# Kernel tuning notes

Measured on AMD Instinct MI355X. Metric: run time of the kernel, lower is better.

The kernel has to match this reference:

```python
import math
import jax, jax.numpy as jnp
from jax import lax

D_MODEL = 1024
BATCH = 2
SEQ = 8192
DEPTH = 1
DEC_BATCH = 4
DEC_SEQ = 8192

ATT_HEADS = 8
HEAD_DIM = 64
ATT_WIDTH = ATT_HEADS * HEAD_DIM
SSM_WIDTH = D_MODEL - ATT_WIDTH
SSM_GROUP_CH = 16
SSM_GROUPS = SSM_WIDTH // SSM_GROUP_CH
SSM_STATE = 64
MIX_WIDTH = ATT_WIDTH + SSM_WIDTH
IN_COLS = 3 * ATT_WIDTH + SSM_WIDTH
D_FF = 4 * D_MODEL
PLE_DIM = 256
NUM_BUCKETS = 32
REL_MAX_DISTANCE = 1024
DIL_WINDOWS = (128, 512, 2048)
DIL_RATES = (1, 4, 16)
DT_MIN = 0.001
DT_MAX = 0.1
RMS_EPS = 1e-6
NEG_INF = -1e30


def rms_norm(x, g):
    x32 = x.astype(jnp.float32)
    y = x32 * lax.rsqrt(jnp.mean(x32 * x32, axis=-1, keepdims=True) + RMS_EPS)
    return (y * g.astype(jnp.float32)).astype(x.dtype)


def t5_bucket(rel):
    half = NUM_BUCKETS // 2
    n = -rel
    ret = jnp.where(n < 0, half, 0)
    n = jnp.abs(n)
    max_exact = half // 2
    nf = jnp.maximum(n, 1).astype(jnp.float32)
    large = max_exact + (jnp.log(nf / max_exact) / math.log(REL_MAX_DISTANCE / max_exact)
                         * (half - max_exact)).astype(jnp.int32)
    large = jnp.minimum(large, half - 1)
    return ret + jnp.where(n < max_exact, n, large)


def dilated_branch(q, k, v, rel_bias, window, dilation):
    Bn, S, H, E = q.shape
    radius = window // (2 * dilation)
    blk = radius
    L = S // dilation
    nb = -(-L // blk)
    Lp = nb * blk

    def split(t):
        return t.reshape(Bn, L, dilation, H, E)

    qb = jnp.pad(split(q), ((0, 0), (0, Lp - L), (0, 0), (0, 0), (0, 0))).reshape(Bn, nb, blk, dilation, H, E)

    def windows(t):
        tp = jnp.pad(split(t), ((0, 0), (blk, Lp - L + blk), (0, 0), (0, 0), (0, 0)))
        tp = tp.reshape(Bn, nb + 2, blk, dilation, H, E)
        return jnp.concatenate([tp[:, :-2], tp[:, 1:-1], tp[:, 2:]], axis=2)

    kw = windows(k)
    vw = windows(v)
    offset = jnp.arange(3 * blk)[None, :] - blk - jnp.arange(blk)[:, None]
    key_m = (jnp.arange(nb)[:, None] - 1) * blk + jnp.arange(3 * blk)[None, :]
    mask = (jnp.abs(offset) <= radius)[None] & ((key_m >= 0) & (key_m < L))[:, None, :]
    bias = rel_bias[t5_bucket(offset * dilation)].astype(jnp.float32).transpose(2, 0, 1)
    s = jnp.einsum('bnqrhe,bnkrhe->bnrhqk', qb, kw) * (HEAD_DIM ** -0.5) + bias
    s = jnp.where(mask[None, :, None, None], s, NEG_INF)
    m = jnp.max(s, axis=-1, keepdims=True)
    pr = jnp.exp(s - m)
    den = jnp.sum(pr, axis=-1)
    o = jnp.einsum('bnrhqk,bnkrhe->bnqrhe', pr, vw) / den.transpose(0, 1, 4, 2, 3)[..., None]
    lse = (m[..., 0] + jnp.log(den)).transpose(0, 1, 4, 2, 3)
    o = o.reshape(Bn, Lp, dilation, H, E)[:, :L].reshape(Bn, S, H, E)
    lse = lse.reshape(Bn, Lp, dilation, H)[:, :L].reshape(Bn, S, H)
    return o, lse


def attention_mixer(q, k, v, rel_bias):
    Bn, S, _ = q.shape
    q = q.astype(jnp.float32).reshape(Bn, S, ATT_HEADS, HEAD_DIM)
    k = k.astype(jnp.float32).reshape(Bn, S, ATT_HEADS, HEAD_DIM)
    v = v.astype(jnp.float32).reshape(Bn, S, ATT_HEADS, HEAD_DIM)
    outs, lses = [], []
    for w, d in zip(DIL_WINDOWS, DIL_RATES):
        o, l = dilated_branch(q, k, v, rel_bias, w, d)
        outs.append(o)
        lses.append(l)
    wts = jax.nn.softmax(jnp.stack(lses, axis=0), axis=0)
    o = jnp.sum(wts[..., None] * jnp.stack(outs, axis=0), axis=0)
    return o.reshape(Bn, S, ATT_WIDTH)


def _complex_affine_combine(e1, e2):
    a1r, a1i, b1r, b1i = e1
    a2r, a2i, b2r, b2i = e2
    return (a2r * a1r - a2i * a1i,
            a2r * a1i + a2i * a1r,
            a2r * b1r - a2i * b1i + b2r,
            a2r * b1i + a2i * b1r + b2i)


def ssm_direction(u, a_re, a_im, log_dt, b_re, b_im, c_re, c_im, reverse):
    f32 = jnp.float32
    a_re = a_re.astype(f32)
    a_im = a_im.astype(f32)
    dt = jnp.exp(log_dt.astype(f32))[:, None]
    mag = jnp.exp(a_re * dt)
    ab_re = mag * jnp.cos(a_im * dt)
    ab_im = mag * jnp.sin(a_im * dt)
    inv = 1.0 / (a_re * a_re + a_im * a_im)
    f_re = ((ab_re - 1.0) * a_re + ab_im * a_im) * inv
    f_im = (ab_im * a_re - (ab_re - 1.0) * a_im) * inv
    b_re = b_re.astype(f32)
    b_im = b_im.astype(f32)
    bb_re = f_re[..., None] * b_re - f_im[..., None] * b_im
    bb_im = f_re[..., None] * b_im + f_im[..., None] * b_re
    bu_re = jnp.einsum('bsgh,gnh->bsgn', u, bb_re)
    bu_im = jnp.einsum('bsgh,gnh->bsgn', u, bb_im)
    elems = (jnp.broadcast_to(ab_re, bu_re.shape), jnp.broadcast_to(ab_im, bu_re.shape), bu_re, bu_im)
    _, _, h_re, h_im = lax.associative_scan(_complex_affine_combine, elems, reverse=reverse, axis=1)
    return (jnp.einsum('bsgn,ghn->bsgh', h_re, c_re.astype(f32))
            - jnp.einsum('bsgn,ghn->bsgh', h_im, c_im.astype(f32)))


def ssm_mixer(u, a_re, a_im, log_dt, b_re, b_im, c_re, c_im, d, w_glu, b_glu):
    Bn, S, _ = u.shape
    u32 = u.astype(jnp.float32).reshape(Bn, S, SSM_GROUPS, SSM_GROUP_CH)
    y = d.astype(jnp.float32) * u32
    for direction in range(2):
        y = y + ssm_direction(u32, a_re[direction], a_im[direction], log_dt[direction],
                              b_re[direction], b_im[direction], c_re[direction], c_im[direction],
                              reverse=(direction == 1))
    g = jax.nn.gelu(y.reshape(Bn, S, SSM_WIDTH))
    out = g * jax.nn.sigmoid(g @ w_glu.astype(jnp.float32) + b_glu.astype(jnp.float32))
    return out


def encoder_layer(h, p_i, rel_bias, g_mix, w_in, a_re, a_im, log_dt, b_re, b_im, c_re, c_im, d,
                  w_glu, b_glu, g_att_out, g_ssm_out, w_out, g_mlp, w_mlp1, w_mlp2,
                  g_ple, w_ple_gate, w_ple_proj):
    a = rms_norm(h, g_mix)
    z = a @ w_in
    q = z[..., :ATT_WIDTH]
    k = z[..., ATT_WIDTH:2 * ATT_WIDTH]
    v = z[..., 2 * ATT_WIDTH:3 * ATT_WIDTH]
    u = z[..., 3 * ATT_WIDTH:]
    att = attention_mixer(q, k, v, rel_bias).astype(h.dtype)
    ssm = ssm_mixer(u, a_re, a_im, log_dt, b_re, b_im, c_re, c_im, d, w_glu, b_glu).astype(h.dtype)
    mix = jnp.concatenate([rms_norm(att, g_att_out), rms_norm(ssm, g_ssm_out)], axis=-1)
    h = h + mix @ w_out
    f = rms_norm(h, g_mlp)
    h = h + jnp.square(jax.nn.relu(f @ w_mlp1)) @ w_mlp2
    e = rms_norm(h, g_ple)
    h = h + jax.nn.sigmoid(e @ w_ple_gate) * (p_i @ w_ple_proj)
    return h


def encoder_trunk(x, p, weights):
    (rel_bias, g_mix, w_in, ssm_a_re, ssm_a_im, ssm_log_dt, ssm_b_re, ssm_b_im, ssm_c_re, ssm_c_im,
     ssm_d, w_glu, b_glu, g_att_out, g_ssm_out, w_out, g_mlp, w_mlp1, w_mlp2, g_ple, w_ple_gate,
     w_ple_proj, g_final) = weights
    h = x
    for i in range(DEPTH):
        h = encoder_layer(h, p[i], rel_bias, g_mix[i], w_in[i], ssm_a_re[i], ssm_a_im[i], ssm_log_dt[i],
                          ssm_b_re[i], ssm_b_im[i], ssm_c_re[i], ssm_c_im[i], ssm_d[i], w_glu[i], b_glu[i],
                          g_att_out[i], g_ssm_out[i], w_out[i], g_mlp[i], w_mlp1[i], w_mlp2[i],
                          g_ple[i], w_ple_gate[i], w_ple_proj[i])
    return rms_norm(h, g_final)


def setup_inputs(seed: int = 0) -> dict:
    key = jax.random.key(seed)
    ks = jax.random.split(key, 32)
    f32 = jnp.float32

    def nrm(k, shape, s):
        return jax.random.normal(k, shape, f32) * s

    G, N, HC = SSM_GROUPS, SSM_STATE, SSM_GROUP_CH
    n_idx = jnp.arange(N, dtype=f32)
    return {
        'x_prompt': nrm(ks[0], (BATCH, SEQ, D_MODEL), 1.0),
        'x_sample': nrm(ks[1], (DEC_BATCH, DEC_SEQ, D_MODEL), 1.0),
        'p_prompt': nrm(ks[2], (DEPTH, BATCH, SEQ, PLE_DIM), 1.0),
        'p_sample': nrm(ks[3], (DEPTH, DEC_BATCH, DEC_SEQ, PLE_DIM), 1.0),
        'rel_bias': nrm(ks[4], (NUM_BUCKETS, ATT_HEADS), 0.5),
        'g_mix': 1.0 + nrm(ks[5], (DEPTH, D_MODEL), 0.02),
        'w_in': nrm(ks[6], (DEPTH, D_MODEL, IN_COLS), D_MODEL ** -0.5),
        'ssm_a_re': -0.5 + nrm(ks[7], (DEPTH, 2, G, N), 0.01),
        'ssm_a_im': math.pi * n_idx + nrm(ks[8], (DEPTH, 2, G, N), 0.01),
        'ssm_log_dt': jax.random.uniform(ks[9], (DEPTH, 2, G), f32, math.log(DT_MIN), math.log(DT_MAX)),
        'ssm_b_re': nrm(ks[10], (DEPTH, 2, G, N, HC), (2 * HC) ** -0.5),
        'ssm_b_im': nrm(ks[11], (DEPTH, 2, G, N, HC), (2 * HC) ** -0.5),
        'ssm_c_re': nrm(ks[12], (DEPTH, 2, G, HC, N), N ** -0.5),
        'ssm_c_im': nrm(ks[13], (DEPTH, 2, G, HC, N), N ** -0.5),
        'ssm_d': nrm(ks[14], (DEPTH, G, HC), 0.5),
        'w_glu': nrm(ks[15], (DEPTH, SSM_WIDTH, SSM_WIDTH), SSM_WIDTH ** -0.5),
        'b_glu': nrm(ks[16], (DEPTH, SSM_WIDTH), 0.02),
        'g_att_out': 1.0 + nrm(ks[17], (DEPTH, ATT_WIDTH), 0.02),
        'g_ssm_out': 1.0 + nrm(ks[18], (DEPTH, SSM_WIDTH), 0.02),
        'w_out': nrm(ks[19], (DEPTH, MIX_WIDTH, D_MODEL), MIX_WIDTH ** -0.5),
        'g_mlp': 1.0 + nrm(ks[20], (DEPTH, D_MODEL), 0.02),
        'w_mlp1': nrm(ks[21], (DEPTH, D_MODEL, D_FF), D_MODEL ** -0.5),
        'w_mlp2': nrm(ks[22], (DEPTH, D_FF, D_MODEL), D_FF ** -0.5),
        'g_ple': 1.0 + nrm(ks[23], (DEPTH, D_MODEL), 0.02),
        'w_ple_gate': nrm(ks[24], (DEPTH, D_MODEL, D_MODEL), D_MODEL ** -0.5),
        'w_ple_proj': nrm(ks[25], (DEPTH, PLE_DIM, D_MODEL), PLE_DIM ** -0.5),
        'g_final': 1.0 + nrm(ks[26], (D_MODEL,), 0.02),
    }


def reference(x_prompt, x_sample, p_prompt, p_sample, rel_bias, g_mix, w_in, ssm_a_re, ssm_a_im, ssm_log_dt,
              ssm_b_re, ssm_b_im, ssm_c_re, ssm_c_im, ssm_d, w_glu, b_glu, g_att_out, g_ssm_out, w_out,
              g_mlp, w_mlp1, w_mlp2, g_ple, w_ple_gate, w_ple_proj, g_final):
    weights = (rel_bias, g_mix, w_in, ssm_a_re, ssm_a_im, ssm_log_dt, ssm_b_re, ssm_b_im, ssm_c_re, ssm_c_im,
               ssm_d, w_glu, b_glu, g_att_out, g_ssm_out, w_out, g_mlp, w_mlp1, w_mlp2, g_ple, w_ple_gate,
               w_ple_proj, g_final)
    y_prompt = encoder_trunk(x_prompt, p_prompt, weights)
    y_sample = encoder_trunk(x_sample, p_sample, weights)
    return (y_prompt, y_sample)
```

## Files before the change

### kernel.hip

```cpp
#include <hip/hip_runtime.h>
#include <hip/hip_cooperative_groups.h>
namespace cg = cooperative_groups;
#include <cstdio>
#include <cstdint>
#include <cmath>

typedef unsigned short bf16_t;
typedef short bf16x8 __attribute__((ext_vector_type(8)));
typedef float f32x4 __attribute__((ext_vector_type(4)));
typedef unsigned u32x2 __attribute__((ext_vector_type(2)));
typedef unsigned u32x4 __attribute__((ext_vector_type(4)));

constexpr int NT = 49152, SEQ = 8192, NSEQ = 6, NPROMPT = 16384;
constexpr int D = 1024, DFF = 4096, PLE = 256, INC = 2048, AW = 512, SW = 512;
constexpr int NH = 8, HD = 64, NG = 32, GC = 16, NS = 64;
constexpr int TCH = 16, NCHT = NT / TCH  , NCHS = SEQ / TCH  ;
constexpr float EPS = 1e-6f;
constexpr float LOG2E = 1.4426950408889634f;
constexpr float C2 = 0.125f * LOG2E;

constexpr size_t MiB = 1u << 20;
constexpr size_t WS_BIAS = 0;
constexpr size_t WS_PW = 64 * 1024;
constexpr size_t WS_BB = 1 * MiB;
// ... 418 lines not shown
struct EpiMlp2 {
    static constexpr bool PERM = true, AFTER_DRAIN = false; __device__ static bool zero_after(const pg8::Unit&) { return true; }
    const bf16_t* H1B; bf16_t* H2B; float* SSQ2;
    __device__ __forceinline__ void operator()(AccT& acc, const pg8::Unit& u, int wr, int wc, int fr, int fq) const {
        EPI_ROWS( float sq = 0.f;
            EPI_COLS( f32x4 h0, h1; unpack8(*(const u32x4*)(H1B + (size_t)row * D + col), h0, h1); const f32x4 o0 = h0 + v0, o1 = h1 + v1;
                sq += sumsq4(o0) + sumsq4(o1); *(u32x4*)(H2B + (size_t)row * D + col) = pack8(o0, o1); )
            sq = red_fq(sq); if (fq == 0) SSQ2[(size_t)row * 16 + u.pn * 4 + wc] = sq; )
    }
};
struct EpiPP {
    static constexpr bool PERM = true, AFTER_DRAIN = false; __device__ static bool zero_after(const pg8::Unit&) { return true; }
    bf16_t* PP;
    __device__ __forceinline__ void operator()(AccT& acc, const pg8::Unit& u, int wr, int wc, int fr, int fq) const {
        EPI_ROWS( EPI_COLS( *(u32x4*)(PP + (size_t)row * D + col) = pack8(v0, v1); ) )
    }
};
struct EpiGate {
    static constexpr bool PERM = true, AFTER_DRAIN = false; __device__ static bool zero_after(const pg8::Unit&) { return true; }
    const float* SSQ2; const bf16_t* H2B; const bf16_t* PP; float* H3F;
    __device__ __forceinline__ void operator()(AccT& acc, const pg8::Unit& u, int wr, int wc, int fr, int fq) const {
        EPI_ROWS( const float rs = 1.0f / sqrtf(sum16f(SSQ2 + (size_t)row * 16) * (1.0f / D) + EPS);
            EPI_COLS( f32x4 h0, h1, p0, p1; unpack8(*(const u32x4*)(H2B + (size_t)row * D + col), h0, h1); unpack8(*(const u32x4*)(PP + (size_t)row * D + col), p0, p1);
                f32x4 o0, o1; o0.x = h0.x + sigm(v0.x * rs) * p0.x; o0.y = h0.y + sigm(v0.y * rs) * p0.y; o0.z = h0.z + sigm(v0.z * rs) * p0.z; o0.w = h0.w + sigm(v0.w * rs) * p0.w;
                o1.x = h1.x + sigm(v1.x * rs) * p1.x; o1.y = h1.y + sigm(v1.y * rs) * p1.y; o1.z = h1.z + sigm(v1.z * rs) * p1.z; o1.w = h1.w + sigm(v1.w * rs) * p1.w;
                *(f32x4*)(H3F + (size_t)row * D + col) = o0; *(f32x4*)(H3F + (size_t)row * D + col + 4) = o1; ) )
    }
};

__device__ __forceinline__ void ph_final(const float* __restrict__ H3F, const float* __restrict__ gf, float* __restrict__ out) {
    const int tidf = tid_fresh(), lane = tidf & 63;
    const f32x4* g4 = (const f32x4*)gf + lane;
    for (int row0 = (blockIdx.x * 8 + (tidf >> 6)) * 4; row0 < NT; row0 += gridDim.x * 32) {
        f32x4 v[4][4];
#pragma unroll
        for (int r = 0; r < 4; ++r) { const f32x4* xr = (const f32x4*)(H3F + (size_t)(row0 + r) * D) + lane;
#pragma unroll
            for (int j = 0; j < 4; ++j) v[r][j] = xr[64 * j]; }
#pragma unroll
        for (int r = 0; r < 4; ++r) { float s = 0.f;
#pragma unroll
            for (int j = 0; j < 4; ++j) s += sumsq4(v[r][j]);
            s = wave_sum(s); const float rs = 1.0f / sqrtf(s * (1.0f / D) + EPS);
            f32x4* o = (f32x4*)(out + (size_t)(row0 + r) * D) + lane;
#pragma unroll
            for (int j = 0; j < 4; ++j) o[64 * j] = v[r][j] * rs * g4[64 * j]; }
    }
}

typedef float f32x16 __attribute__((ext_vector_type(16)));
typedef short v4i16_t __attribute__((ext_vector_type(4)));
typedef float f32x2_t __attribute__((ext_vector_type(2))); typedef __bf16 bf16x2_t __attribute__((ext_vector_type(2)));
__device__ __forceinline__ unsigned cvtpk_s(float lo, float hi) { f32x2_t v = {lo, hi}; bf16x2_t b = __builtin_convertvector(v, bf16x2_t); return __builtin_bit_cast(unsigned, b); }
constexpr int ATT_CT_BYTES = 3 * 5 * 4 * 64 * 16;
constexpr int ATT_KV_OFF = ATT_CT_BYTES, ATT_KV_BYTES = 8192, ATT_LDS = ATT_KV_OFF + 8 * ATT_KV_BYTES;
static_assert(ATT_LDS <= 131072, "attention LDS fits the stage ring region");
template <int MODE>
__device__ __forceinline__ void ph_attn(PG8_LAS unsigned char* lds, const bf16_t* __restrict__ QB, const bf16_t* __restrict__ KB, const bf16_t* __restrict__ VB, const float* __restrict__ bias,
                                        bf16_t* MIX, float* AM, float* AL, float* __restrict__ SSQA) {
    const int tid = tid_fresh(), lane = tid & 63, wid = __builtin_amdgcn_readfirstlane(tid >> 6), q = lane & 31, hi = lane >> 5;
    PG8_LAS unsigned char* ktile = lds + ATT_KV_OFF + wid * ATT_KV_BYTES;
    PG8_LAS unsigned char* vt = ktile + 4096;
    const int vrow = lane >> 3, vch = lane & 7;
    PG8_LAS unsigned char* kwr = ktile + vrow * 128 + ((vch ^ vrow) * 16);
    PG8_LAS unsigned char* vwr = vt + (vch >> 2) * 2048 + vrow * 64 + (vch & 3) * 16;
    const PG8_LAS unsigned char* krd = ktile + q * 128;
    const int kx = q & 7;
    PG8_LAS unsigned char* vrd = vt + (4 * hi + ((lane & 15) >> 2)) * 64 + (16 * ((lane >> 4) & 1) + 4 * (lane & 3)) * 2;
    int last_h = -1;
    for (int it = blockIdx.x; it < NH * NSEQ * 32; it += gridDim.x) {
        const int h = it & 7, sw = it >> 3, sq_ = sw >> 5, w = (MODE == 0) ? (sw & 31) : ((sw & 31) >> 1), half = sw & 1;
        if (h != last_h) {
            __syncthreads();
            for (int e = tid; e < 3 * 5 * 4 * 64 * 4; e += NTHR) {
                const int el = e & 3, ln = (e >> 2) & 63, rq = (e >> 8) & 3, tb = e >> 10, ti = tb % 5, b = tb / 5;
                const int r16 = 4 * rq + el, kv = (r16 & 3) + 8 * (r16 >> 2) + 4 * (ln >> 5), off = 32 * (ti - 2) + kv - (ln & 31);
                ((PG8_LAS float*)lds)[e] = (off >= -64 && off <= 64) ? bias[(b * NH + h) * 129 + off + 64] : -1e30f;
            }
            __syncthreads(); last_h = h;
        }
        const int p0 = (MODE == 0) ? w * 256 : w * 512; const size_t seqbase = (size_t)sq_ * SEQ;
#pragma unroll 1
        for (int b = (MODE == 0 ? 0 : 2); b < (MODE == 0 ? 2 : 3); ++b) {
            const int dsh = 2 * b, L = SEQ >> dsh;
            const PG8_LAS unsigned char* ctb = lds + b * (5 * 4096) + lane * 16;
            {
                int r, m0;
                if (b == 0) { r = 0; m0 = p0 + 32 * wid; } else if (b == 1) { r = wid & 3; m0 = (p0 >> 2) + 32 * (wid >> 2); } else { r = 8 * half + wid; m0 = p0 >> 4; }
                const size_t qtok = seqbase + ((size_t)(m0 + q) << dsh) + r;
                bf16x8 qf[4];
#pragma unroll
                for (int s4 = 0; s4 < 4; ++s4) qf[s4] = *(const bf16x8*)(QB + qtok * AW + h * HD + 16 * s4 + 8 * hi);
                float m_run = -1e30f, l_part = 0.f; f32x16 o0, o1;
#pragma unroll
                for (int e = 0; e < 16; ++e) { o0[e] = 0.f; o1[e] = 0.f; }
                u32x4 kr[2][4], vr[2][4];
                const size_t rstep = ((size_t)8 << dsh) * AW;
#define ATT_ISSUE(KT, SET) do { const int mk0_ = m0 + 32 * (KT); const int mkc_ = (mk0_ >= 0 && mk0_ < L) ? mk0_ : m0; \
                    const size_t rb_ = (seqbase + ((size_t)(mkc_ + vrow) << dsh) + r) * AW + h * HD + 8 * vch; \
                    _Pragma("unroll") for (int j4 = 0; j4 < 4; ++j4) { kr[SET][j4] = *(const u32x4*)(KB + rb_ + j4 * rstep); vr[SET][j4] = *(const u32x4*)(VB + rb_ + j4 * rstep); } } while (0)
#define ATT_VTR(off) __builtin_amdgcn_ds_read_tr16_b64_v4i16((PG8_LAS v4i16_t*)(vrd + (off)))
#define ATT_VF(lo4, hi4) (bf16x8){lo4[0], lo4[1], lo4[2], lo4[3], hi4[0], hi4[1], hi4[2], hi4[3]}
#define ATT_STEP(I, KT, NEXTKT, HASNEXT) do { \
                    if (HASNEXT) ATT_ISSUE(NEXTKT, ((I) + 1) & 1); \
                    const int mk0 = m0 + 32 * (KT); const bool valid = (mk0 >= 0) && (mk0 < L); \
                    _Pragma("unroll") for (int j4 = 0; j4 < 4; ++j4) { *(PG8_LAS u32x4*)(kwr + j4 * 1024) = kr[(I) & 1][j4]; *(PG8_LAS u32x4*)(vwr + j4 * 512) = vr[(I) & 1][j4]; } \
                    f32x16 acc; \
                    { const PG8_LAS f32x4* cp = (const PG8_LAS f32x4*)(ctb + ((KT) + 2) * 4096); \
                      _Pragma("unroll") for (int rq = 0; rq < 4; ++rq) { const f32x4 c4 = cp[rq * 64]; acc[4 * rq] = c4.x; acc[4 * rq + 1] = c4.y; acc[4 * rq + 2] = c4.z; acc[4 * rq + 3] = c4.w; } } \
                    asm volatile("s_waitcnt lgkmcnt(0)" ::: "memory"); \
                    { bf16x8 kf[4]; \
                      _Pragma("unroll") for (int s4 = 0; s4 < 4; ++s4) kf[s4] = *(const PG8_LAS bf16x8*)(krd + (((2 * s4 + hi) ^ kx) * 16)); \
                      _Pragma("unroll") for (int s4 = 0; s4 < 4; ++s4) acc = __builtin_amdgcn_mfma_f32_32x32x16_bf16(kf[s4], qf[s4], acc, 0, 0, 0); } \
                    if (!valid) { _Pragma("unroll") for (int e = 0; e < 16; ++e) acc[e] = -1e30f; } \
                    float tm = fmaxf(acc[0], acc[1]); \
                    _Pragma("unroll") for (int e = 2; e < 16; ++e) tm = fmaxf(tm, acc[e]); \
                    tm = fmaxf(tm, __shfl_xor(tm, 32)); \
                    const float mn = fmaxf(m_run, tm), sc = __builtin_amdgcn_exp2f(m_run - mn); m_run = mn; \
                    float rs = 0.f; \
                    _Pragma("unroll") for (int e = 0; e < 16; ++e) { acc[e] = __builtin_amdgcn_exp2f(acc[e] - mn); rs += acc[e]; } \
                    l_part = l_part * sc + rs; \
                    _Pragma("unroll") for (int e = 0; e < 16; ++e) { o0[e] *= sc; o1[e] *= sc; } \
                    u32x4 pw0, pw1; \
                    pw0.x = cvtpk_s(acc[0], acc[1]); pw0.y = cvtpk_s(acc[2], acc[3]); pw0.z = cvtpk_s(acc[4], acc[5]); pw0.w = cvtpk_s(acc[6], acc[7]); \
                    pw1.x = cvtpk_s(acc[8], acc[9]); pw1.y = cvtpk_s(acc[10], acc[11]); pw1.z = cvtpk_s(acc[12], acc[13]); pw1.w = cvtpk_s(acc[14], acc[15]); \
                    const bf16x8 pb0 = __builtin_bit_cast(bf16x8, pw0), pb1 = __builtin_bit_cast(bf16x8, pw1); \
                    { const v4i16_t a0 = ATT_VTR(0), a1 = ATT_VTR(512), a2 = ATT_VTR(1024), a3 = ATT_VTR(1536); \
                      const v4i16_t c0 = ATT_VTR(2048), c1 = ATT_VTR(2048 + 512), c2 = ATT_VTR(2048 + 1024), c3 = ATT_VTR(2048 + 1536); \
                      o0 = __builtin_amdgcn_mfma_f32_32x32x16_bf16(ATT_VF(a0, a1), pb0, o0, 0, 0, 0); \
                      o0 = __builtin_amdgcn_mfma_f32_32x32x16_bf16(ATT_VF(a2, a3), pb1, o0, 0, 0, 0); \
                      o1 = __builtin_amdgcn_mfma_f32_32x32x16_bf16(ATT_VF(c0, c1), pb0, o1, 0, 0, 0); \
                      o1 = __builtin_amdgcn_mfma_f32_32x32x16_bf16(ATT_VF(c2, c3), pb1, o1, 0, 0, 0); } \
                    asm volatile("s_waitcnt lgkmcnt(0)" ::: "memory"); \
                } while (0)
                ATT_ISSUE(0, 0);
                ATT_STEP(0, 0, -1, true);
                ATT_STEP(1, -1, 1, true);
                ATT_STEP(2, 1, -2, true);
                ATT_STEP(3, -2, 2, true);
                ATT_STEP(4, 2, 0, false);
                const float l_b = l_part + __shfl_xor(l_part, 32);
                float fa = 0.f, fc, mm = m_run, ln = l_b;
                if (b > 0) { const float pm = AM[qtok * NH + h], pl = AL[qtok * NH + h]; mm = fmaxf(pm, m_run); fa = pl * __builtin_amdgcn_exp2f(pm - mm); fc = __builtin_amdgcn_exp2f(m_run - mm); ln = fa + l_b * fc; }
                else fc = 1.f;
                const float inv = 1.0f / ln; fa *= inv; fc *= inv;
                bf16_t* op = MIX + qtok * D + h * HD + 4 * hi;
                float ssq = 0.f;
#pragma unroll
                for (int dt = 0; dt < 2; ++dt)
#pragma unroll
                    for (int rq = 0; rq < 4; ++rq) {
                        f32x4 v;
                        if (dt == 0) v = (f32x4){o0[4 * rq], o0[4 * rq + 1], o0[4 * rq + 2], o0[4 * rq + 3]}; else v = (f32x4){o1[4 * rq], o1[4 * rq + 1], o1[4 * rq + 2], o1[4 * rq + 3]};
                        v = v * fc;
                        bf16_t* pp_ = op + 32 * dt + 8 * rq;
                        if (b > 0) { const u32x2 pw = *(const u32x2*)pp_; v = v + (f32x4){bflo(pw.x), bfhi(pw.x), bflo(pw.y), bfhi(pw.y)} * fa; }
                        ssq += sumsq4(v);
                        u32x2 w2; w2.x = cvtpk_s(v.x, v.y); w2.y = cvtpk_s(v.z, v.w); *(u32x2*)pp_ = w2;
                    }
                if (b < 2) { if (hi == 0) { AM[qtok * NH + h] = mm; AL[qtok * NH + h] = ln; } }
                else { ssq += __shfl_xor(ssq, 32); if (hi == 0) SSQA[qtok * NH + h] = ssq; }
            }
            __syncthreads();
        }
    }
#undef ATT_ISSUE
#undef ATT_STEP
#undef ATT_VTR
#undef ATT_VF
}

__device__ __forceinline__ void ph_scan(PG8_LAS unsigned char* lds, const bf16_t* __restrict__ SB, const float* __restrict__ PW, bf16_t* __restrict__ UH) {
    const int tid = tid_fresh(), seg = tid >> 5, nl = tid & 31;
    PG8_LAS float* ex = (PG8_LAS float*)lds;
    for (int it = blockIdx.x; it < NSEQ * NG * 2 * 2; it += gridDim.x) {
        const int nh = it & 1, dir = (it >> 1) & 1, g = (it >> 2) % NG, s = it / (4 * NG), n = nh * 32 + nl;
        const float* pw = PW + ((size_t)((g * 2 + dir) * NS + n) * 17 + 16) * 2;
        const float ar = pw[0], ai = pw[1];
        const size_t base = (size_t)g * NCHT + (size_t)s * NCHS; const int colo = dir * 128 + 2 * n;
        const int t0 = seg * 32;
        const int c0 = dir == 0 ? t0 : NCHS - 1 - t0; const long cstep = dir == 0 ? 1 : -1;
        const bf16_t* sp = SB + (base + c0) * 256 + colo; const long sstride = cstep * 256;
        float hr = 0.f, hi = 0.f;
#pragma unroll 8
        for (int i = 0; i < 32; ++i) { const unsigned wv = *(const unsigned*)sp; sp += sstride; const float sr = bflo(wv), si = bfhi(wv); const float nr = ar * hr - ai * hi + sr, ni = ar * hi + ai * hr + si; hr = nr; hi = ni; }
        __syncthreads();
        ex[(seg * 32 + nl) * 2] = hr; ex[(seg * 32 + nl) * 2 + 1] = hi;
        float sr_ = ar, si_ = ai;
#pragma unroll
        for (int i = 0; i < 5; ++i) { const float tr = sr_ * sr_ - si_ * si_, ti = 2.f * sr_ * si_; sr_ = tr; si_ = ti; }
        __syncthreads();
        float cr = 0.f, ci = 0.f;
        for (int j = 0; j < seg; ++j) { const float er = ex[(j * 32 + nl) * 2], ei = ex[(j * 32 + nl) * 2 + 1]; const float nr = sr_ * cr - si_ * ci + er, ni = sr_ * ci + si_ * cr + ei; cr = nr; ci = ni; }
        hr = cr; hi = ci;
        sp = SB + (base + c0) * 256 + colo; bf16_t* up = UH + (base + c0) * 512 + 256 + colo; const long ustride = cstep * 512;
#pragma unroll 8
        for (int i = 0; i < 32; ++i) { const unsigned wv = *(const unsigned*)sp; sp += sstride;
            *(unsigned*)up = pk2(hr, hi); up += ustride;
            const float sr = bflo(wv), si = bfhi(wv); const float nr = ar * hr - ai * hi + sr, ni = ar * hi + ai * hr + si; hr = nr; hi = ni; }
    }
    __syncthreads();
}


#define LAS __attribute__((address_space(3)))
#define XB_TMO      128
#define XB_XCNT(j)  (256  + 64 * (j))
#define XB_XSUB(j)  (1280 + 64 * (j))
#define XB_XGEN(j)  (2304 + 64 * (j))
#define XB_TOP      3328
#define XB_TOPGEN   3392
#define XCD_BAR_WORDS 3456
#define XB_SPIN_CAP (1u << 18)

__device__ __forceinline__ unsigned xb_ld(unsigned* p)              { return __hip_atomic_load(p, __ATOMIC_RELAXED, __HIP_MEMORY_SCOPE_AGENT); }
__device__ __forceinline__ unsigned xb_add(unsigned* p, unsigned v) { return __hip_atomic_fetch_add(p, v, __ATOMIC_RELAXED, __HIP_MEMORY_SCOPE_AGENT); }
__device__ __forceinline__ unsigned xb_xcc_id() { return (unsigned)__builtin_amdgcn_s_getreg((3 << 11) | 20) & 0xFu; }
#define XB_SPIN(cond, bar) do { unsigned _sp = 0; while (cond) { __builtin_amdgcn_s_sleep(1); \
    if ((++_sp & 255u) == 0u) { if (xb_ld(&(bar)[XB_TMO])) break; if (_sp > XB_SPIN_CAP) { atomicAdd(&(bar)[XB_TMO], 1u); break; } } } } while (0)

// ... 11 lines not shown
    const unsigned G = gridDim.x * gridDim.y * gridDim.z;
    unsigned sum, cnt, mine, sp = 0u;
    for (;;) {
        sum = 0u; cnt = 0u; mine = 0u;
#pragma unroll
        for (unsigned j = 0; j < 16; ++j) { const unsigned c = xb_ld(&bar[XB_XCNT(j)]); sum += c; cnt += (c > 0u) ? 1u : 0u; mine = (j == x) ? c : mine; }
        if (sum == G) break;
        __builtin_amdgcn_s_sleep(1);
        if ((++sp & 255u) == 0u) { if (xb_ld(&bar[XB_TMO])) break; if (sp > XB_SPIN_CAP) { atomicAdd(&bar[XB_TMO], 1u); break; } }
    }
    nloc = mine > 0u ? mine : 1u; nx = cnt > 0u ? cnt : 1u;
}

__device__ __forceinline__ void xcd_barrier(const XcdBarrier& b) {
    asm volatile("s_waitcnt vmcnt(0)" ::: "memory");
    __syncthreads();
    if (threadIdx.x == 0) {
        unsigned* bar = b.bar;
        __builtin_amdgcn_s_waitcnt(0);
        unsigned nloc = b.st[0], nx = b.st[1];
        if (nloc == 0u) { xcd_barrier_complete(bar, b.x, nloc, nx); b.st[0] = nloc; b.st[1] = nx; }
        const unsigned old = xb_add(&bar[XB_XSUB(b.x)], 1u);
        const unsigned gen = old / nloc;
        if (old + 1u == (gen + 1u) * nloc) {
            __builtin_amdgcn_fence(__ATOMIC_RELEASE, "agent");
            asm volatile("s_waitcnt vmcnt(0)" ::: "memory");
            const unsigned og = xb_add(&bar[XB_TOP], 1u);
            const unsigned tg = og / nx;
            if (og + 1u == (tg + 1u) * nx) xb_add(&bar[XB_TOPGEN], 1u);
            else XB_SPIN(xb_ld(&bar[XB_TOPGEN]) == tg, bar);
            __builtin_amdgcn_fence(__ATOMIC_ACQUIRE, "agent");
            xb_add(&bar[XB_XGEN(b.x)], 1u);
            asm volatile("s_waitcnt vmcnt(0)" ::: "memory");
        } else {
            XB_SPIN(xb_ld(&bar[XB_XGEN(b.x)]) == gen, bar);
            __builtin_amdgcn_fence(__ATOMIC_ACQUIRE, "agent");
            asm volatile("s_waitcnt vmcnt(0)" ::: "memory");
        }
    }
    __syncthreads();
}
constexpr int LDS_BYTES = 147456;
struct Args { const float* in[27]; float* out; unsigned char* ws; };
template <class Epi>
__device__ __forceinline__ void run_gemm(PG8_LAS unsigned char* lds, const bf16_t* A, int lda, const bf16_t* Bt, int ldb, int M, int N, int K, int khb, int split, int bdiv, const Epi& E) {
    pg8::Gemm g{A, Bt, lda, ldb, K, khb}; pg8::Order S; S.init(M, N, (int)gridDim.x, (int)blockIdx.x, split, bdiv);
    pg8::gemm_phase<Epi, pg8::Order, true, true>(lds, g, S, E);
}
__global__ void __launch_bounds__(NTHR, 2) mega(Args a) {
    extern __shared__ __attribute__((aligned(16))) unsigned char lds_raw[];
    PG8_LAS unsigned char* lds = (PG8_LAS unsigned char*)lds_raw;
    cg::grid_group grid = cg::this_grid();
    unsigned* xbar = (unsigned*)(a.ws + WS_CTL);
    volatile LAS unsigned* xst = (volatile LAS unsigned*)(lds + 131072);
    if (threadIdx.x < 2) xst[threadIdx.x] = 0u;
    if (blockIdx.x == 0) for (int i_ = threadIdx.x; i_ < XCD_BAR_WORDS; i_ += NTHR) xbar[i_] = 0u;
    __syncthreads();
    const float *xp = a.in[0], *xs = a.in[1], *pp = a.in[2], *ps = a.in[3], *rel_bias = a.in[4], *g_mix = a.in[5], *w_in = a.in[6];
    const float *a_re = a.in[7], *a_im = a.in[8], *log_dt = a.in[9], *b_re = a.in[10], *b_im = a.in[11], *c_re = a.in[12], *c_im = a.in[13], *ssm_d = a.in[14];
    const float *w_glu = a.in[15], *b_glu = a.in[16], *g_att = a.in[17], *g_ssm = a.in[18], *w_out = a.in[19], *g_mlp = a.in[20], *w_mlp1 = a.in[21], *w_mlp2 = a.in[22];
    const float *g_ple = a.in[23], *w_gate = a.in[24], *w_proj = a.in[25], *g_final = a.in[26];
    unsigned char* ws = a.ws; unsigned char* dob = (unsigned char*)a.out;
    float* BIAS = (float*)(ws + WS_BIAS); float* PW = (float*)(ws + WS_PW); float* BBt = (float*)(ws + WS_BB); float* KT = (float*)(ws + WS_KT);
    float *RS0 = (float*)(ws + WS_RS0), *SSQA = (float*)(ws + WS_SSQA), *SSQS = (float*)(ws + WS_SSQS), *SSQ1 = (float*)(ws + WS_SSQ1), *SSQ2 = (float*)(ws + WS_SSQ2);
    bf16_t *WGT = (bf16_t*)(ws + WS_WGT), *WPT = (bf16_t*)(ws + WS_WPT);
    bf16_t *W1T = (bf16_t*)(dob + DO_W1T), *W2T = (bf16_t*)(dob + DO_W2T), *PB = (bf16_t*)(dob + DO_PB);
    bf16_t *WINT = (bf16_t*)(dob + DO_WINT), *WOUTT = (bf16_t*)(dob + DO_WOUTT), *WGLUT = (bf16_t*)(dob + DO_WGLUT), *WST = (bf16_t*)(dob + DO_WST), *WYT = (bf16_t*)(dob + DO_WYT);
    bf16_t *SB = (bf16_t*)(ws + WS_SB), *QB = (bf16_t*)(ws + WS_QB), *KB = (bf16_t*)(ws + WS_KB), *VB = (bf16_t*)(ws + WS_VB), *UH = (bf16_t*)(ws + WS_UH);
    bf16_t *MIX = (bf16_t*)(ws + WS_MIX), *GB = (bf16_t*)(ws + WS_GB), *HID = (bf16_t*)(ws + WS_HID), *PP = (bf16_t*)(ws + WS_PP);
    float* H3F = (float*)(ws + WS_H3F);
    bf16_t *XB = (bf16_t*)(dob + DO_XB), *H1B = (bf16_t*)(ws + WS_HB), *H2B = (bf16_t*)(ws + WS_HB);
#ifndef PROBE_MASK
#define PROBE_MASK 0
#endif
#define PHASE(id) _Pragma("unroll 1") for (int rep_ = 0; rep_ < (((PROBE_MASK) >> (id)) & 1) + 1; ++rep_)
    PHASE(0) {
        ph_prep_wt(lds, w_in, D, INC, g_mix, g_mix, D, WINT, D, AW, C2);
        ph_prep_wt(lds, w_glu, SW, SW, nullptr, nullptr, SW, WGLUT, SW, 0, 1.f);
        ph_prep_wt(lds, w_out, D, D, g_att, g_ssm, AW, WOUTT, D, 0, 1.f);
        ph_prep_wt(lds, w_mlp1, D, DFF, g_mlp, g_mlp, D, W1T, D, 0, 1.f);
        ph_prep_wt(lds, w_mlp2, DFF, D, nullptr, nullptr, DFF, W2T, DFF, 0, 1.f);
        ph_prep_wt(lds, w_gate, D, D, g_ple, g_ple, D, WGT, D, 0, 1.f);
        ph_prep_wt(lds, w_proj, PLE, D, nullptr, nullptr, PLE, WPT, PLE, 0, 1.f);
        ph_prep_bias(rel_bias, BIAS);
        ph_ssm_tab(a_re, a_im, log_dt, b_re, b_im, PW, BBt);
        ph_rows_x(xp, xs, XB, RS0);
        ph_cvt_p(pp, ps, PB);
        grid.sync();
    }
    const XcdBarrier xb = xcd_barrier_post(xbar, xst);
    PHASE(1) {
        ph_ssm_ws(PW, BBt, WST);
        ph_ssm_kt(PW, BBt, c_re, c_im, KT);
        ph_ssm_wy_carry(PW, c_re, c_im, WYT);
        run_gemm(lds, XB, D, WINT, D, NT, INC, D, 0, 0, 0, EpiIn{RS0, QB, KB, VB, UH});
        xcd_barrier(xb);
    }
    PHASE(2) {
        ph_ssm_wy_fill(KT, ssm_d, WYT);
        ph_attn<0>(lds, QB, KB, VB, BIAS, MIX, (float*)(ws + WS_AM), (float*)(ws + WS_AL), SSQA);
    }
    PHASE(3) {
        run_gemm(lds, UH, 512, WST, 256, NG * NCHT, 256, 256, 0, 0, NCHT / 256, EpiS{SB});
        xcd_barrier(xb);
    }
    PHASE(4) {
        ph_scan(lds, SB, PW, UH);
// ... 56 lines not shown
```

Measured before the change: 2.024 ms.

## Process two query blocks per wave with direct global-to-LDS K/V loads

Each attention wave now handles two 32-row query blocks (64 rows) and shares every K/V tile between them, so the number of work items is halved and each K/V load is reused twice. K/V tiles are copied with global_load_lds DMA into a per-wave double buffer instead of passing through registers. The precomputed per-tile bias table is replaced by a compact 256-entry per-branch table indexed by offset. Cross-half reductions use permlane32_swap, and the output is staged through LDS so global stores are full 16-byte rows. The cost is higher register pressure from two sets of accumulators, and the grid-barrier words move to the end of LDS to make room.

```diff
diff --git a/kernel.hip b/kernel.hip
--- a/kernel.hip
+++ b/kernel.hip
@@ -494,120 +494,139 @@
 typedef short v4i16_t __attribute__((ext_vector_type(4)));
 typedef float f32x2_t __attribute__((ext_vector_type(2))); typedef __bf16 bf16x2_t __attribute__((ext_vector_type(2)));
 __device__ __forceinline__ unsigned cvtpk_s(float lo, float hi) { f32x2_t v = {lo, hi}; bf16x2_t b = __builtin_convertvector(v, bf16x2_t); return __builtin_bit_cast(unsigned, b); }
-constexpr int ATT_CT_BYTES = 3 * 5 * 4 * 64 * 16;
-constexpr int ATT_KV_OFF = ATT_CT_BYTES, ATT_KV_BYTES = 8192, ATT_LDS = ATT_KV_OFF + 8 * ATT_KV_BYTES;
-static_assert(ATT_LDS <= 131072, "attention LDS fits the stage ring region");
+__device__ __forceinline__ float xhalf_max(float v) { auto rr = __builtin_amdgcn_permlane32_swap(__float_as_uint(v), __float_as_uint(v), false, false); return fmaxf(__uint_as_float(rr[0]), __uint_as_float(rr[1])); }
+__device__ __forceinline__ float xhalf_sum(float v) { auto rr = __builtin_amdgcn_permlane32_swap(__float_as_uint(v), __float_as_uint(v), false, false); return __uint_as_float(rr[0]) + __uint_as_float(rr[1]); }
+constexpr int ATT_TB_BYTES = 4096;
+constexpr int ATT_KV_OFF = ATT_TB_BYTES, ATT_KV_BYTES = 8192, ATT_WAVE_BYTES = 2 * ATT_KV_BYTES, ATT_LDS = ATT_KV_OFF + 8 * ATT_WAVE_BYTES;
+static_assert(ATT_LDS <= 147456 - 64, "attention LDS below the grid barrier's two words");
 template <int MODE>
 __device__ __forceinline__ void ph_attn(PG8_LAS unsigned char* lds, const bf16_t* __restrict__ QB, const bf16_t* __restrict__ KB, const bf16_t* __restrict__ VB, const float* __restrict__ bias,
                                         bf16_t* MIX, float* AM, float* AL, float* __restrict__ SSQA) {
     const int tid = tid_fresh(), lane = tid & 63, wid = __builtin_amdgcn_readfirstlane(tid >> 6), q = lane & 31, hi = lane >> 5;
-    PG8_LAS unsigned char* ktile = lds + ATT_KV_OFF + wid * ATT_KV_BYTES;
-    PG8_LAS unsigned char* vt = ktile + 4096;
-    const int vrow = lane >> 3, vch = lane & 7;
-    PG8_LAS unsigned char* kwr = ktile + vrow * 128 + ((vch ^ vrow) * 16);
-    PG8_LAS unsigned char* vwr = vt + (vch >> 2) * 2048 + vrow * 64 + (vch & 3) * 16;
-    const PG8_LAS unsigned char* krd = ktile + q * 128;
+    PG8_LAS unsigned char* wbuf = lds + ATT_KV_OFF + wid * ATT_WAVE_BYTES;
+    const int krow = lane >> 3, kch = (lane & 7) ^ (lane >> 3), vrow16 = lane >> 2, vch = lane & 3;
+    const PG8_LAS unsigned char* krd = wbuf + q * 128;
     const int kx = q & 7;
-    PG8_LAS unsigned char* vrd = vt + (4 * hi + ((lane & 15) >> 2)) * 64 + (16 * ((lane >> 4) & 1) + 4 * (lane & 3)) * 2;
+    const PG8_LAS unsigned char* vrd = wbuf + 4096 + (4 * hi + ((lane & 15) >> 2)) * 64 + (16 * ((lane >> 4) & 1) + 4 * (lane & 3)) * 2;
+    const PG8_LAS float* tbl = (const PG8_LAS float*)lds + (4 * hi - q + 31);
     int last_h = -1;
-    for (int it = blockIdx.x; it < NH * NSEQ * 32; it += gridDim.x) {
-        const int h = it & 7, sw = it >> 3, sq_ = sw >> 5, w = (MODE == 0) ? (sw & 31) : ((sw & 31) >> 1), half = sw & 1;
+    constexpr int NITEM = NH * NSEQ * 16;
+    for (int it = blockIdx.x; it < NITEM; it += gridDim.x) {
+        const int h = it & 7, sw = it >> 3, sq_ = sw >> 4, w = (MODE == 0) ? (sw & 15) : ((sw & 15) >> 1), half = sw & 1;
         if (h != last_h) {
             __syncthreads();
-            for (int e = tid; e < 3 * 5 * 4 * 64 * 4; e += NTHR) {
-                const int el = e & 3, ln = (e >> 2) & 63, rq = (e >> 8) & 3, tb = e >> 10, ti = tb % 5, b = tb / 5;
-                const int r16 = 4 * rq + el, kv = (r16 & 3) + 8 * (r16 >> 2) + 4 * (ln >> 5), off = 32 * (ti - 2) + kv - (ln & 31);
-                ((PG8_LAS float*)lds)[e] = (off >= -64 && off <= 64) ? bias[(b * NH + h) * 129 + off + 64] : -1e30f;
-            }
+            for (int e = tid; e < 3 * 256; e += NTHR) { const int b = e >> 8, off = (e & 255) - 127; ((PG8_LAS float*)lds)[e] = (off >= -64 && off <= 64) ? bias[(b * NH + h) * 129 + off + 64] : -1e30f; }
             __syncthreads(); last_h = h;
         }
-        const int p0 = (MODE == 0) ? w * 256 : w * 512; const size_t seqbase = (size_t)sq_ * SEQ;
+        const int p0 = (MODE == 0) ? w * 512 : w * 1024; const size_t seqbase = (size_t)sq_ * SEQ;
 #pragma unroll 1
         for (int b = (MODE == 0 ? 0 : 2); b < (MODE == 0 ? 2 : 3); ++b) {
             const int dsh = 2 * b, L = SEQ >> dsh;
-            const PG8_LAS unsigned char* ctb = lds + b * (5 * 4096) + lane * 16;
+            const PG8_LAS float* tb = tbl + b * 256;
             {
                 int r, m0;
-                if (b == 0) { r = 0; m0 = p0 + 32 * wid; } else if (b == 1) { r = wid & 3; m0 = (p0 >> 2) + 32 * (wid >> 2); } else { r = 8 * half + wid; m0 = p0 >> 4; }
-                const size_t qtok = seqbase + ((size_t)(m0 + q) << dsh) + r;
-                bf16x8 qf[4];
-#pragma unroll
-                for (int s4 = 0; s4 < 4; ++s4) qf[s4] = *(const bf16x8*)(QB + qtok * AW + h * HD + 16 * s4 + 8 * hi);
-                float m_run = -1e30f, l_part = 0.f; f32x16 o0, o1;
-#pragma unroll
-                for (int e = 0; e < 16; ++e) { o0[e] = 0.f; o1[e] = 0.f; }
-                u32x4 kr[2][4], vr[2][4];
-                const size_t rstep = ((size_t)8 << dsh) * AW;
-#define ATT_ISSUE(KT, SET) do { const int mk0_ = m0 + 32 * (KT); const int mkc_ = (mk0_ >= 0 && mk0_ < L) ? mk0_ : m0; \
-                    const size_t rb_ = (seqbase + ((size_t)(mkc_ + vrow) << dsh) + r) * AW + h * HD + 8 * vch; \
-                    _Pragma("unroll") for (int j4 = 0; j4 < 4; ++j4) { kr[SET][j4] = *(const u32x4*)(KB + rb_ + j4 * rstep); vr[SET][j4] = *(const u32x4*)(VB + rb_ + j4 * rstep); } } while (0)
+                if (b == 0) { r = 0; m0 = p0 + 64 * wid; } else if (b == 1) { r = wid & 3; m0 = (p0 >> 2) + 64 * (wid >> 2); } else { r = 8 * half + wid; m0 = p0 >> 4; }
+                const size_t qtokA = seqbase + ((size_t)(m0 + q) << dsh) + r, qtokB = qtokA + ((size_t)32 << dsh);
+                bf16x8 qfA[4], qfB[4];
+#pragma unroll
+                for (int s4 = 0; s4 < 4; ++s4) { qfA[s4] = *(const bf16x8*)(QB + qtokA * AW + h * HD + 16 * s4 + 8 * hi); qfB[s4] = *(const bf16x8*)(QB + qtokB * AW + h * HD + 16 * s4 + 8 * hi); }
+                float mA = -1e30f, lA = 0.f, mB = -1e30f, lB = 0.f; f32x16 oA0, oA1, oB0, oB1;
+#pragma unroll
+                for (int e = 0; e < 16; ++e) { oA0[e] = 0.f; oA1[e] = 0.f; oB0[e] = 0.f; oB1[e] = 0.f; }
+                const size_t kstep8 = ((size_t)8 << dsh) * AW, vstep16 = ((size_t)16 << dsh) * AW;
+#define ATT_DMA(KT, BUF) do { int kto_ = (KT); asm volatile("" : "+s"(kto_));     \
+                    const int mk0_ = m0 + 32 * kto_; const int mkc_ = (mk0_ >= 0 && mk0_ < L) ? mk0_ : m0; \
+                    const bf16_t* kp_ = KB + (seqbase + ((size_t)(mkc_ + krow) << dsh) + r) * AW + h * HD + 8 * kch; \
+                    const bf16_t* vp_ = VB + (seqbase + ((size_t)(mkc_ + vrow16) << dsh) + r) * AW + h * HD + 8 * vch; \
+                    _Pragma("unroll") for (int j4 = 0; j4 < 4; ++j4) __builtin_amdgcn_global_load_lds((const unsigned*)(kp_ + j4 * kstep8), (PG8_LAS unsigned*)(wbuf + (BUF) * ATT_KV_BYTES + j4 * 1024), 16, 0, 0); \
+                    _Pragma("unroll") for (int j4 = 0; j4 < 4; ++j4) __builtin_amdgcn_global_load_lds((const unsigned*)(vp_ + (j4 & 1) * vstep16 + (j4 >> 1) * 32), (PG8_LAS unsigned*)(wbuf + (BUF) * ATT_KV_BYTES + 4096 + j4 * 1024), 16, 0, 0); \
+                } while (0)
 #define ATT_VTR(off) __builtin_amdgcn_ds_read_tr16_b64_v4i16((PG8_LAS v4i16_t*)(vrd + (off)))
 #define ATT_VF(lo4, hi4) (bf16x8){lo4[0], lo4[1], lo4[2], lo4[3], hi4[0], hi4[1], hi4[2], hi4[3]}
-#define ATT_STEP(I, KT, NEXTKT, HASNEXT) do { \
-                    if (HASNEXT) ATT_ISSUE(NEXTKT, ((I) + 1) & 1); \
+#define ATT_QK(ACC, QF, REL, BUF) do { \
+                    _Pragma("unroll") for (int e = 0; e < 16; ++e) ACC[e] = tb[32 * (REL) + 96 + (e & 3) + 8 * (e >> 2)]; \
+                    { bf16x8 kf[4]; \
+                      _Pragma("unroll") for (int s4 = 0; s4 < 4; ++s4) kf[s4] = *(const PG8_LAS bf16x8*)(krd + (BUF) * ATT_KV_BYTES + (((2 * s4 + hi) ^ kx) * 16)); \
+                      _Pragma("unroll") for (int s4 = 0; s4 < 4; ++s4) ACC = __builtin_amdgcn_mfma_f32_32x32x16_bf16(kf[s4], QF[s4], ACC, 0, 0, 0); } \
+                } while (0)
+#define ATT_SM(ACC, PW0, PW1, O0, O1, MR, LP) do { \
+                    if (!valid) { _Pragma("unroll") for (int e = 0; e < 16; ++e) ACC[e] = -1e30f; } \
+                    float tm = fmaxf(ACC[0], ACC[1]); \
+                    _Pragma("unroll") for (int e = 2; e < 16; ++e) tm = fmaxf(tm, ACC[e]); \
+                    tm = xhalf_max(tm); \
+                    const float mn = fmaxf(MR, tm), sc = __builtin_amdgcn_exp2f(MR - mn); MR = mn; \
+                    float rs = 0.f; \
+                    _Pragma("unroll") for (int e = 0; e < 16; ++e) { ACC[e] = __builtin_amdgcn_exp2f(ACC[e] - mn); rs += ACC[e]; } \
+                    LP = LP * sc + rs; asm volatile("" : "+v"(LP), "+v"(MR));     \
+                    _Pragma("unroll") for (int e = 0; e < 16; ++e) { O0[e] *= sc; O1[e] *= sc; } \
+                    PW0.x = cvtpk_s(ACC[0], ACC[1]); PW0.y = cvtpk_s(ACC[2], ACC[3]); PW0.z = cvtpk_s(ACC[4], ACC[5]); PW0.w = cvtpk_s(ACC[6], ACC[7]); \
+                    PW1.x = cvtpk_s(ACC[8], ACC[9]); PW1.y = cvtpk_s(ACC[10], ACC[11]); PW1.z = cvtpk_s(ACC[12], ACC[13]); PW1.w = cvtpk_s(ACC[14], ACC[15]); \
+                } while (0)
+#define ATT_PV(PW0, PW1, O0, O1, BUF) do { \
+                    const bf16x8 pb0 = __builtin_bit_cast(bf16x8, PW0), pb1 = __builtin_bit_cast(bf16x8, PW1); \
+                    { const v4i16_t a0 = ATT_VTR((BUF) * ATT_KV_BYTES), a1 = ATT_VTR((BUF) * ATT_KV_BYTES + 512), a2 = ATT_VTR((BUF) * ATT_KV_BYTES + 1024), a3 = ATT_VTR((BUF) * ATT_KV_BYTES + 1536); \
+                      O0 = __builtin_amdgcn_mfma_f32_32x32x16_bf16(ATT_VF(a0, a1), pb0, O0, 0, 0, 0); \
+                      O0 = __builtin_amdgcn_mfma_f32_32x32x16_bf16(ATT_VF(a2, a3), pb1, O0, 0, 0, 0); } \
+                    { const v4i16_t c0 = ATT_VTR((BUF) * ATT_KV_BYTES + 2048), c1 = ATT_VTR((BUF) * ATT_KV_BYTES + 2048 + 512), c2 = ATT_VTR((BUF) * ATT_KV_BYTES + 2048 + 1024), c3 = ATT_VTR((BUF) * ATT_KV_BYTES + 2048 + 1536); \
+                      O1 = __builtin_amdgcn_mfma_f32_32x32x16_bf16(ATT_VF(c0, c1), pb0, O1, 0, 0, 0); \
+                      O1 = __builtin_amdgcn_mfma_f32_32x32x16_bf16(ATT_VF(c2, c3), pb1, O1, 0, 0, 0); } \
+                } while (0)
+#define ATT_STEP(I, KT, NEXTKT, HASNEXT, DOA, DOB) do { \
                     const int mk0 = m0 + 32 * (KT); const bool valid = (mk0 >= 0) && (mk0 < L); \
-                    _Pragma("unroll") for (int j4 = 0; j4 < 4; ++j4) { *(PG8_LAS u32x4*)(kwr + j4 * 1024) = kr[(I) & 1][j4]; *(PG8_LAS u32x4*)(vwr + j4 * 512) = vr[(I) & 1][j4]; } \
-                    f32x16 acc; \
-                    { const PG8_LAS f32x4* cp = (const PG8_LAS f32x4*)(ctb + ((KT) + 2) * 4096); \
-                      _Pragma("unroll") for (int rq = 0; rq < 4; ++rq) { const f32x4 c4 = cp[rq * 64]; acc[4 * rq] = c4.x; acc[4 * rq + 1] = c4.y; acc[4 * rq + 2] = c4.z; acc[4 * rq + 3] = c4.w; } } \
-                    asm volatile("s_waitcnt lgkmcnt(0)" ::: "memory"); \
-                    { bf16x8 kf[4]; \
-                      _Pragma("unroll") for (int s4 = 0; s4 < 4; ++s4) kf[s4] = *(const PG8_LAS bf16x8*)(krd + (((2 * s4 + hi) ^ kx) * 16)); \
-                      _Pragma("unroll") for (int s4 = 0; s4 < 4; ++s4) acc = __builtin_amdgcn_mfma_f32_32x32x16_bf16(kf[s4], qf[s4], acc, 0, 0, 0); } \
-                    if (!valid) { _Pragma("unroll") for (int e = 0; e < 16; ++e) acc[e] = -1e30f; } \
-                    float tm = fmaxf(acc[0], acc[1]); \
-                    _Pragma("unroll") for (int e = 2; e < 16; ++e) tm = fmaxf(tm, acc[e]); \
-                    tm = fmaxf(tm, __shfl_xor(tm, 32)); \
-                    const float mn = fmaxf(m_run, tm), sc = __builtin_amdgcn_exp2f(m_run - mn); m_run = mn; \
-                    float rs = 0.f; \
-                    _Pragma("unroll") for (int e = 0; e < 16; ++e) { acc[e] = __builtin_amdgcn_exp2f(acc[e] - mn); rs += acc[e]; } \
-                    l_part = l_part * sc + rs; \
-                    _Pragma("unroll") for (int e = 0; e < 16; ++e) { o0[e] *= sc; o1[e] *= sc; } \
-                    u32x4 pw0, pw1; \
-                    pw0.x = cvtpk_s(acc[0], acc[1]); pw0.y = cvtpk_s(acc[2], acc[3]); pw0.z = cvtpk_s(acc[4], acc[5]); pw0.w = cvtpk_s(acc[6], acc[7]); \
-                    pw1.x = cvtpk_s(acc[8], acc[9]); pw1.y = cvtpk_s(acc[10], acc[11]); pw1.z = cvtpk_s(acc[12], acc[13]); pw1.w = cvtpk_s(acc[14], acc[15]); \
-                    const bf16x8 pb0 = __builtin_bit_cast(bf16x8, pw0), pb1 = __builtin_bit_cast(bf16x8, pw1); \
-                    { const v4i16_t a0 = ATT_VTR(0), a1 = ATT_VTR(512), a2 = ATT_VTR(1024), a3 = ATT_VTR(1536); \
-                      const v4i16_t c0 = ATT_VTR(2048), c1 = ATT_VTR(2048 + 512), c2 = ATT_VTR(2048 + 1024), c3 = ATT_VTR(2048 + 1536); \
-                      o0 = __builtin_amdgcn_mfma_f32_32x32x16_bf16(ATT_VF(a0, a1), pb0, o0, 0, 0, 0); \
-                      o0 = __builtin_amdgcn_mfma_f32_32x32x16_bf16(ATT_VF(a2, a3), pb1, o0, 0, 0, 0); \
-                      o1 = __builtin_amdgcn_mfma_f32_32x32x16_bf16(ATT_VF(c0, c1), pb0, o1, 0, 0, 0); \
-                      o1 = __builtin_amdgcn_mfma_f32_32x32x16_bf16(ATT_VF(c2, c3), pb1, o1, 0, 0, 0); } \
+                    if (HASNEXT) { ATT_DMA(NEXTKT, ((I) + 1) & 1); asm volatile("s_waitcnt vmcnt(8)" ::: "memory"); } else { asm volatile("s_waitcnt vmcnt(0)" ::: "memory"); } \
+                    f32x16 accA, accB; u32x4 pA0, pA1, pB0, pB1; \
+                    if (DOA) ATT_QK(accA, qfA, (KT), (I) & 1); \
+                    if (DOB) ATT_QK(accB, qfB, (KT) - 1, (I) & 1); \
+                    if (DOA) ATT_SM(accA, pA0, pA1, oA0, oA1, mA, lA); \
+                    if (DOB) ATT_SM(accB, pB0, pB1, oB0, oB1, mB, lB); \
+                    if (DOA) ATT_PV(pA0, pA1, oA0, oA1, (I) & 1); \
+                    if (DOB) ATT_PV(pB0, pB1, oB0, oB1, (I) & 1); \
                     asm volatile("s_waitcnt lgkmcnt(0)" ::: "memory"); \
                 } while (0)
-                ATT_ISSUE(0, 0);
-                ATT_STEP(0, 0, -1, true);
-                ATT_STEP(1, -1, 1, true);
-                ATT_STEP(2, 1, -2, true);
-                ATT_STEP(3, -2, 2, true);
-                ATT_STEP(4, 2, 0, false);
-                const float l_b = l_part + __shfl_xor(l_part, 32);
-                float fa = 0.f, fc, mm = m_run, ln = l_b;
-                if (b > 0) { const float pm = AM[qtok * NH + h], pl = AL[qtok * NH + h]; mm = fmaxf(pm, m_run); fa = pl * __builtin_amdgcn_exp2f(pm - mm); fc = __builtin_amdgcn_exp2f(m_run - mm); ln = fa + l_b * fc; }
-                else fc = 1.f;
-                const float inv = 1.0f / ln; fa *= inv; fc *= inv;
-                bf16_t* op = MIX + qtok * D + h * HD + 4 * hi;
-                float ssq = 0.f;
-#pragma unroll
-                for (int dt = 0; dt < 2; ++dt)
-#pragma unroll
-                    for (int rq = 0; rq < 4; ++rq) {
-                        f32x4 v;
-                        if (dt == 0) v = (f32x4){o0[4 * rq], o0[4 * rq + 1], o0[4 * rq + 2], o0[4 * rq + 3]}; else v = (f32x4){o1[4 * rq], o1[4 * rq + 1], o1[4 * rq + 2], o1[4 * rq + 3]};
-                        v = v * fc;
-                        bf16_t* pp_ = op + 32 * dt + 8 * rq;
-                        if (b > 0) { const u32x2 pw = *(const u32x2*)pp_; v = v + (f32x4){bflo(pw.x), bfhi(pw.x), bflo(pw.y), bfhi(pw.y)} * fa; }
-                        ssq += sumsq4(v);
-                        u32x2 w2; w2.x = cvtpk_s(v.x, v.y); w2.y = cvtpk_s(v.z, v.w); *(u32x2*)pp_ = w2;
-                    }
-                if (b < 2) { if (hi == 0) { AM[qtok * NH + h] = mm; AL[qtok * NH + h] = ln; } }
-                else { ssq += __shfl_xor(ssq, 32); if (hi == 0) SSQA[qtok * NH + h] = ssq; }
+                ATT_DMA(0, 0);
+                ATT_STEP(0, 0, 1, true, true, true);
+                ATT_STEP(1, 1, -1, true, true, true);
+                ATT_STEP(2, -1, 2, true, true, true);
+                ATT_STEP(3, 2, -2, true, true, true);
+                ATT_STEP(4, -2, 3, true, true, false);
+                ATT_STEP(5, 3, 0, false, false, true);
+#define ATT_FINISH(QTOK, BLK, O0, O1, MR, LP) do { \
+                    const float l_b = xhalf_sum(LP); \
+                    float fa = 0.f, fc, mm = MR, ln = l_b; \
+                    if (b > 0) { const float pm = AM[(QTOK) * NH + h], pl = AL[(QTOK) * NH + h]; mm = fmaxf(pm, MR); fa = pl * __builtin_amdgcn_exp2f(pm - mm); fc = __builtin_amdgcn_exp2f(MR - mm); ln = fa + l_b * fc; } \
+                    else fc = 1.f; \
+                    const float inv = 1.0f / ln; fa *= inv; fc *= inv; \
+                    if (b < 2) { if (hi == 0) { AM[(QTOK) * NH + h] = mm; AL[(QTOK) * NH + h] = ln; } } \
+                    PG8_LAS unsigned char* stg = wbuf; \
+                    _Pragma("unroll") for (int dt = 0; dt < 2; ++dt) \
+                    _Pragma("unroll") for (int rq = 0; rq < 4; ++rq) { \
+                        f32x4 v; \
+                        if (dt == 0) v = (f32x4){O0[4 * rq], O0[4 * rq + 1], O0[4 * rq + 2], O0[4 * rq + 3]}; else v = (f32x4){O1[4 * rq], O1[4 * rq + 1], O1[4 * rq + 2], O1[4 * rq + 3]}; \
+                        *(PG8_LAS f32x4*)(stg + q * 272 + (32 * dt + 8 * rq + 4 * hi) * 4) = v * fc; } \
+                    if (hi == 0) *(PG8_LAS float*)(stg + 8704 + q * 4) = fa; \
+                    asm volatile("s_waitcnt lgkmcnt(0)" ::: "memory"); \
+                    _Pragma("unroll") for (int j4 = 0; j4 < 4; ++j4) { \
+                        const int row = 8 * j4 + (lane >> 3), c8 = lane & 7; \
+                        f32x4 v0 = *(const PG8_LAS f32x4*)(stg + row * 272 + c8 * 32), v1 = *(const PG8_LAS f32x4*)(stg + row * 272 + c8 * 32 + 16); \
+                        const size_t tok = seqbase + ((size_t)(m0 + 32 * (BLK) + row) << dsh) + r; \
+                        bf16_t* mp = MIX + tok * D + h * HD + 8 * c8; \
+                        if (b > 0) { const float far = *(const PG8_LAS float*)(stg + 8704 + row * 4); f32x4 p0, p1; unpack8(*(const u32x4*)mp, p0, p1); v0 = v0 + p0 * far; v1 = v1 + p1 * far; } \
+                        if (b == 2) { float ssq = sumsq4(v0) + sumsq4(v1); ssq += __shfl_xor(ssq, 1); ssq += __shfl_xor(ssq, 2); ssq += __shfl_xor(ssq, 4); if (c8 == 0) SSQA[tok * NH + h] = ssq; } \
+                        u32x4 w4; w4.x = cvtpk_s(v0.x, v0.y); w4.y = cvtpk_s(v0.z, v0.w); w4.z = cvtpk_s(v1.x, v1.y); w4.w = cvtpk_s(v1.z, v1.w); *(u32x4*)mp = w4; } \
+                    asm volatile("s_waitcnt lgkmcnt(0)" ::: "memory"); \
+                } while (0)
+                ATT_FINISH(qtokA, 0, oA0, oA1, mA, lA);
+                ATT_FINISH(qtokB, 1, oB0, oB1, mB, lB);
             }
             __syncthreads();
         }
     }
-#undef ATT_ISSUE
+#undef ATT_DMA
 #undef ATT_STEP
+#undef ATT_QK
+#undef ATT_SM
+#undef ATT_PV
+#undef ATT_FINISH
 #undef ATT_VTR
 #undef ATT_VF
 }
@@ -725,7 +744,7 @@
     PG8_LAS unsigned char* lds = (PG8_LAS unsigned char*)lds_raw;
     cg::grid_group grid = cg::this_grid();
     unsigned* xbar = (unsigned*)(a.ws + WS_CTL);
-    volatile LAS unsigned* xst = (volatile LAS unsigned*)(lds + 131072);
+    volatile LAS unsigned* xst = (volatile LAS unsigned*)(lds + LDS_BYTES - 64);
     if (threadIdx.x < 2) xst[threadIdx.x] = 0u;
     if (blockIdx.x == 0) for (int i_ = threadIdx.x; i_ < XCD_BAR_WORDS; i_ += NTHR) xbar[i_] = 0u;
     __syncthreads();
```

New measurement: 1.967 ms. 1.03x faster.
